# Kernel optimization log

Hardware: AMD Instinct MI355X
Metric: run time of the kernel (lower is better)

The kernel has to match this reference:

```python
"""Hybrid bidirectional encoder layer (parallel gated branches), applied to two request batches with the same weights.

Inputs:  x_prompt (BATCH, SEQ, D_MODEL), x_sample (DEC_BATCH, DEC_SEQ, D_MODEL), plus weights.
Outputs: (y_prompt (BATCH, SEQ, D_MODEL), y_sample (DEC_BATCH, DEC_SEQ, D_MODEL)).

Per layer:
  h = RMSNorm(x); z = h @ W_in  (one combined projection, columns split into
      [sgu_u | sgu_v | q | k | v | gate_A | gate_B])
  branch A: chunked spatial gating unit  u * (W_s[g] v_chunk + b[g])  (full 128x128 per group, bidirectional)
  branch B: banded windowed GQA (|i-j| <= 128) with QK-norm, T5 relative bias, per-head sink logit
  x = x + (sigmoid(gate_A) * A + sigmoid(gate_B) * B) @ W_o
  x = x + relu(RMSNorm(x) @ W1)^2 @ W2
"""
import math
import jax, jax.numpy as jnp
from jax import lax

D_MODEL = 1024
BATCH = 8
SEQ = 4096
DEPTH = 1
DEC_BATCH = 8
DEC_SEQ = 8192

CHUNK = 128
SGU_WIDTH = D_MODEL
SGU_GROUPS = 8
SGU_GROUP_DIM = SGU_WIDTH // SGU_GROUPS
N_HEADS = 8
N_KV_HEADS = 2
HEAD_DIM = D_MODEL // N_HEADS
Q_PER_KV = N_HEADS // N_KV_HEADS
WINDOW = 128
BLOCK = 128
N_BUCKETS = 32
MAX_DISTANCE = 128
D_FF = 4 * D_MODEL
EPS = 1e-6
NEG_INF = -1e30
SPLITS = [SGU_WIDTH,
          2 * SGU_WIDTH,
          2 * SGU_WIDTH + N_HEADS * HEAD_DIM,
          2 * SGU_WIDTH + (N_HEADS + N_KV_HEADS) * HEAD_DIM,
          2 * SGU_WIDTH + (N_HEADS + 2 * N_KV_HEADS) * HEAD_DIM,
          2 * SGU_WIDTH + (N_HEADS + 2 * N_KV_HEADS) * HEAD_DIM + D_MODEL]
IN_COLS = SPLITS[-1] + D_MODEL


def rms_norm(x, g):
    xf = x.astype(jnp.float32)
    y = xf * lax.rsqrt(jnp.mean(xf * xf, axis=-1, keepdims=True) + EPS)
    return (y * g.astype(jnp.float32)).astype(x.dtype)


def t5_bucket(rel):
    nb = N_BUCKETS // 2
    max_exact = nb // 2
    ret = jnp.where(rel > 0, nb, 0)
    n = jnp.abs(rel)
    nf = jnp.maximum(n, 1).astype(jnp.float32)
    large = max_exact + (jnp.log(nf / max_exact) / math.log(MAX_DISTANCE / max_exact)
                         * (nb - max_exact)).astype(jnp.int32)
    large = jnp.minimum(large, nb - 1)
    return ret + jnp.where(n < max_exact, n, large)


def sgu_mixer(u, v, g_norm, w_s, b_s):
    B, S, _ = u.shape
    u = jax.nn.gelu(u)
    v = rms_norm(jax.nn.gelu(v), g_norm)
    vc = v.reshape(B, S // CHUNK, CHUNK, SGU_GROUPS, SGU_GROUP_DIM)
    mixed = jnp.einsum('gpq,bnqgc->bnpgc', w_s, vc) + b_s.T[None, None, :, :, None]
    return u * mixed.reshape(B, S, SGU_WIDTH)


def band_blocks(t):
    B, S, K, D = t.shape
    nblk = S // BLOCK
    tp = jnp.pad(t, ((0, 0), (BLOCK, BLOCK), (0, 0), (0, 0))).reshape(B, nblk + 2, BLOCK, K, D)
    return jnp.concatenate([tp[:, :-2], tp[:, 1:-1], tp[:, 2:]], axis=2)


def window_attention(q, k, v, q_g, k_g, sink, rel_bias):
    B, S, _ = q.shape
    nblk = S // BLOCK
    q = rms_norm(q.reshape(B, S, N_HEADS, HEAD_DIM), q_g)
    k = rms_norm(k.reshape(B, S, N_KV_HEADS, HEAD_DIM), k_g)
    v = v.reshape(B, S, N_KV_HEADS, HEAD_DIM)
    qb = q.reshape(B, nblk, BLOCK, N_KV_HEADS, Q_PER_KV, HEAD_DIM)
    kb = band_blocks(k)
    vb = band_blocks(v)
    s = jnp.einsum('bnpkgd,bnrkd->bnkgpr', qb, kb).astype(jnp.float32) * (HEAD_DIM ** -0.5)
    p_idx = jnp.arange(BLOCK, dtype=jnp.int32)[:, None]
    r_idx = jnp.arange(3 * BLOCK, dtype=jnp.int32)[None, :]
    rel = r_idx - BLOCK - p_idx
    bias = rel_bias.astype(jnp.float32)[t5_bucket(rel)]
    bias = jnp.transpose(bias, (2, 0, 1)).reshape(N_KV_HEADS, Q_PER_KV, BLOCK, 3 * BLOCK)
    in_window = jnp.abs(rel) <= WINDOW
    key_pos = (jnp.arange(nblk, dtype=jnp.int32)[:, None] - 1) * BLOCK + r_idx
    in_range = (key_pos >= 0) & (key_pos < S)
    mask = in_window[None, :, :] & in_range[:, None, :]
    s = jnp.where(mask[None, :, None, None, :, :], s + bias[None, None], NEG_INF)
    sink_l = sink.astype(jnp.float32).reshape(N_KV_HEADS, Q_PER_KV)[None, None, :, :, None, None]
    m = jnp.maximum(jnp.max(s, axis=-1, keepdims=True), sink_l)
    e = jnp.exp(s - m)
    probs = e / (jnp.sum(e, axis=-1, keepdims=True) + jnp.exp(sink_l - m))
    o = jnp.einsum('bnkgpr,bnrkd->bnpkgd', probs.astype(vb.dtype), vb)
    return o.reshape(B, S, N_HEADS * HEAD_DIM)


def encoder_layer(x, rel_bias, norm1_g, w_in, sgu_g, w_s, b_s, q_g, k_g, sink, w_o,
                  norm2_g, w_ff1, w_ff2):
    h = rms_norm(x, norm1_g)
    z = h @ w_in
    u, v, q, k, vv, ga, gb = jnp.split(z, SPLITS, axis=-1)
    ya = sgu_mixer(u, v, sgu_g, w_s, b_s)
    yb = window_attention(q, k, vv, q_g, k_g, sink, rel_bias)
    merged = jax.nn.sigmoid(ga) * ya + jax.nn.sigmoid(gb) * yb
    x = x + merged @ w_o
    h2 = rms_norm(x, norm2_g)
    return x + jnp.square(jax.nn.relu(h2 @ w_ff1)) @ w_ff2


def setup_inputs(seed: int = 0) -> dict:
    key = jax.random.key(seed)
    ks = jax.random.split(key, 16)
    f32 = jnp.float32
    nrm = lambda k, shape, s: jax.random.normal(k, shape, f32) * s
    return {
        "x_prompt": nrm(ks[0], (BATCH, SEQ, D_MODEL), 1.0),
        "x_sample": nrm(ks[1], (DEC_BATCH, DEC_SEQ, D_MODEL), 1.0),
        "rel_bias": nrm(ks[2], (N_BUCKETS, N_HEADS), 0.5),
        "norm1_g": 1.0 + nrm(ks[3], (DEPTH, D_MODEL), 0.02),
        "w_in": nrm(ks[4], (DEPTH, D_MODEL, IN_COLS), D_MODEL ** -0.5),
        "sgu_norm_g": 1.0 + nrm(ks[5], (DEPTH, SGU_WIDTH), 0.02),
        "w_spatial": nrm(ks[6], (DEPTH, SGU_GROUPS, CHUNK, CHUNK), CHUNK ** -0.5),
        "b_spatial": 1.0 + nrm(ks[7], (DEPTH, SGU_GROUPS, CHUNK), 0.02),
        "q_norm_g": 1.0 + nrm(ks[8], (DEPTH, HEAD_DIM), 0.02),
        "k_norm_g": 1.0 + nrm(ks[9], (DEPTH, HEAD_DIM), 0.02),
        "sink_logit": nrm(ks[10], (DEPTH, N_HEADS), 0.5),
        "w_o": nrm(ks[11], (DEPTH, D_MODEL, D_MODEL), D_MODEL ** -0.5),
        "norm2_g": 1.0 + nrm(ks[12], (DEPTH, D_MODEL), 0.02),
        "w_ff1": nrm(ks[13], (DEPTH, D_MODEL, D_FF), D_MODEL ** -0.5),
        "w_ff2": nrm(ks[14], (DEPTH, D_FF, D_MODEL), D_FF ** -0.5),
    }


def reference(x_prompt, x_sample, rel_bias, norm1_g, w_in, sgu_norm_g, w_spatial, b_spatial,
              q_norm_g, k_norm_g, sink_logit, w_o, norm2_g, w_ff1, w_ff2):
    def trunk(x):
        for l in range(DEPTH):
            x = encoder_layer(x, rel_bias, norm1_g[l], w_in[l], sgu_norm_g[l], w_spatial[l],
                              b_spatial[l], q_norm_g[l], k_norm_g[l], sink_logit[l], w_o[l],
                              norm2_g[l], w_ff1[l], w_ff2[l])
        return x
    y_prompt = trunk(x_prompt)
    y_sample = trunk(x_sample)
    return (y_prompt, y_sample)
```

## Files before the change

kernel.hip:

```cpp
#include <hip/hip_runtime.h>
#include <hip/hip_cooperative_groups.h>
#include <cstdio>
namespace cg = cooperative_groups;

#define LAS __attribute__((address_space(3)))
typedef unsigned short bf16_t;
typedef short bf16x8 __attribute__((ext_vector_type(8)));
typedef float f32x4 __attribute__((ext_vector_type(4)));
typedef float f32x16 __attribute__((ext_vector_type(16)));
typedef unsigned u32x4 __attribute__((ext_vector_type(4)));
typedef unsigned u32x2 __attribute__((ext_vector_type(2)));

#ifndef PROBE_DUP
#define PROBE_DUP -1
#endif
#ifndef N_LAUNCHES
#define N_LAUNCHES 1
#endif

constexpr int MP = 8 * 4096, MS = 8 * 8192, MTOK = MP + MS;
constexpr int DM = 1024, NIN = 5632, DFF = 4096;
constexpr float EPS = 1e-6f;
constexpr float LOG2E = 1.4426950408889634f;
constexpr size_t MiB = 1u << 20;
// ... 6 lines not shown
constexpr size_t WS_HID = 224 * MiB;
constexpr size_t WS_PART = 992 * MiB;
constexpr size_t WS_END = 1000 * MiB;
constexpr size_t DO_H = 0, DO_GVT = 192 * MiB;

constexpr int KT_PITCH = 272, VT_PITCH = 264;
constexpr int R_KT = 0, R_VT = 34816, R_GV = 68608;
constexpr int EX_WAVE = 17408, EX_T2 = 8704;
constexpr int R_TB = 139264, TB_N = 320, R_RSTD = R_TB + 8 * TB_N * 4, R_RED = R_RSTD + 512;
constexpr int LDS_BYTES = 155648;
static_assert(R_RED + 4096 <= LDS_BYTES, "lds map");

__device__ __forceinline__ unsigned cvt_pk_bf16(float lo, float hi) { unsigned r; asm volatile("v_cvt_pk_bf16_f32 %0, %1, %2" : "=v"(r) : "v"(lo), "v"(hi)); return r; }
__device__ __forceinline__ float bf_lo(unsigned w) { return __uint_as_float(w << 16); }
__device__ __forceinline__ float bf_hi(unsigned w) { return __uint_as_float(w & 0xffff0000u); }
__device__ __forceinline__ float gelu_tanh(float x) { const float t = x * (1.0f + 0.044715f * x * x) * (-2.302208198f); return x * __builtin_amdgcn_rcpf(1.0f + __builtin_amdgcn_exp2f(t)); }
__device__ __forceinline__ float sigmoidf(float x) { return __builtin_amdgcn_rcpf(1.0f + __builtin_amdgcn_exp2f(-LOG2E * x)); }

namespace pg8 {
constexpr int BM = 256, BK = 64, HALF = 128, HTB = HALF * BK * 2, STAGE_BYTES = 8 * HTB, NXCD = 8, WGM = 8;
__host__ __device__ __forceinline__ int lds_byte(int r, int c) { const int st = (r >> 4) * 2 + (c >> 5), rr = r & 15, cc = c & 31, ob = rr * 64 + cc * 2; return st * 1024 + (ob ^ (((ob >> 9) & 1) << 5)); }
__host__ __device__ __forceinline__ void stage_rc(int b, int& R, int& C) { const int st = b / 1024, sb = b % 1024, swz = sb ^ (((sb >> 9) & 1) << 5); R = (st >> 1) * 16 + swz / 64; C = (st & 1) * 32 + (swz % 64) / 2; }
__host__ __device__ __forceinline__ int perm32(int rho) { const int n = rho >> 4, i = rho & 15; return 8 * (i >> 2) + 4 * n + (i & 3); }
struct Unit { int pm, pn; };
struct StaticOrder {
    int nM, nN, nwg, G, c;
    __device__ void init(int M, int N, int G_, int c_) { nM = M / BM; nN = N / BM; nwg = nM * nN; G = G_; c = c_; }
    __device__ bool next(int i, Unit& u) const {
        const long L = (long)i * G + c; if (L >= nwg) return false;
        int wgid = (int)L; { const int q = nwg / NXCD, r = nwg % NXCD, xcd = wgid % NXCD, off = wgid / NXCD; wgid = (xcd < r ? xcd * (q + 1) : r * (q + 1) + (xcd - r) * q) + off; }
// ... 95 lines not shown
#undef PG8_WAIT_V
#undef PG8_WAIT_L
#undef PG8_BAR
#undef PG8_SCHED
}
}
using pg8::Unit;

struct Args { const float* in[15]; float* out; unsigned char* ws; int ph_lo, ph_hi; };
enum { I_XP = 0, I_XS, I_RELB, I_N1G, I_WIN, I_SGUG, I_WS, I_BS, I_QG, I_KG, I_SINK, I_WO, I_N2G, I_W1, I_W2 };

struct P1Ptrs { const bf16_t* H; const bf16_t* Wt;
    __device__ __forceinline__ void get(const Unit& u, const char*& a, const char*& b) const {
        const char* hp = (const char*)H + (size_t)u.pm * 512 * DM; const char* wp = (const char*)Wt + (size_t)u.pn * 512 * DM;
        if (u.pn < 17) { a = hp; b = wp; } else { a = wp; b = hp; } } };
struct EpiP1 {
    unsigned char* ws; unsigned char* dout;
    __device__ __forceinline__ void operator()(const f32x4 (&acc)[2][2][4][2], const Unit& u, int ui, int wr, int wc, int fr, int fq) const {
        bf16_t* base; size_t ld; int row0, col0, act;
        const int pn = u.pn;
        if (pn < 4)       { base = (bf16_t*)(ws + WS_U);  ld = DM;  row0 = u.pm * 256; col0 = pn * 256;        act = 1; }
        else if (pn < 8)  { base = (bf16_t*)(ws + WS_Q);  ld = DM;  row0 = u.pm * 256; col0 = (pn - 4) * 256;  act = 0; }
        else if (pn < 9)  { base = (bf16_t*)(ws + WS_K);  ld = 256; row0 = u.pm * 256; col0 = 0;               act = 0; }
        else if (pn < 13) { base = (bf16_t*)(ws + WS_SA); ld = DM;  row0 = u.pm * 256; col0 = (pn - 9) * 256;  act = 2; }
        else if (pn < 17) { base = (bf16_t*)(ws + WS_SB); ld = DM;  row0 = u.pm * 256; col0 = (pn - 13) * 256; act = 2; }
        else if (pn < 21) { base = (bf16_t*)(dout + DO_GVT); ld = MTOK; row0 = (pn - 17) * 256; col0 = u.pm * 256; act = 1; }
        else              { base = (bf16_t*)(ws + WS_VT); ld = MTOK; row0 = 0; col0 = u.pm * 256; act = 0; }
        const int r0 = row0 + wr * 64 + fr, c0 = col0 + wc * 32 + 8 * fq;
#pragma unroll
        for (int ai = 0; ai < 2; ++ai)
#pragma unroll
            for (int m = 0; m < 4; ++m) { bf16_t* rowp = base + (size_t)(r0 + ai * 128 + m * 16) * ld + c0;
#pragma unroll
                for (int bj = 0; bj < 2; ++bj) { f32x4 v0 = acc[ai][bj][m][0], v1 = acc[ai][bj][m][1];
                    if (act == 1) {
#pragma unroll
                        for (int j = 0; j < 4; ++j) { v0[j] = gelu_tanh(v0[j]); v1[j] = gelu_tanh(v1[j]); } }
                    else if (act == 2) {
#pragma unroll
                        for (int j = 0; j < 4; ++j) { v0[j] = sigmoidf(v0[j]); v1[j] = sigmoidf(v1[j]); } }
                    u32x4 w; w.x = cvt_pk_bf16(v0[0], v0[1]); w.y = cvt_pk_bf16(v0[2], v0[3]); w.z = cvt_pk_bf16(v1[0], v1[1]); w.w = cvt_pk_bf16(v1[2], v1[3]);
                    *(u32x4*)(rowp + bj * 128) = w; } }
    }
};
struct EpiWo {
    const float* xp; const float* xs; bf16_t* xb; float* part;
    __device__ __forceinline__ void operator()(const f32x4 (&acc)[2][2][4][2], const Unit& u, int ui, int wr, int wc, int fr, int fq) const {
        const int row0 = u.pm * 256 + wr * 64 + fr, col0 = u.pn * 256 + wc * 32 + 8 * fq;
        const float* xb0 = (u.pm * 256 < MP) ? xp : xs - (size_t)MP * DM;
#pragma unroll
        for (int ai = 0; ai < 2; ++ai) {
            f32x4 xv[4][2][2];
#pragma unroll
            for (int m = 0; m < 4; ++m)
#pragma unroll
                for (int bj = 0; bj < 2; ++bj) { const float* p = xb0 + (size_t)(row0 + ai * 128 + m * 16) * DM + col0 + bj * 128; xv[m][bj][0] = *(const f32x4*)p; xv[m][bj][1] = *(const f32x4*)(p + 4); }
#pragma unroll
            for (int m = 0; m < 4; ++m) { const int row = row0 + ai * 128 + m * 16; const size_t off = (size_t)row * DM + col0; float ss = 0.f;
#pragma unroll
                for (int bj = 0; bj < 2; ++bj) {
                    const f32x4 v0 = acc[ai][bj][m][0] + xv[m][bj][0], v1 = acc[ai][bj][m][1] + xv[m][bj][1];
                    u32x4 w; w.x = cvt_pk_bf16(v0[0], v0[1]); w.y = cvt_pk_bf16(v0[2], v0[3]); w.z = cvt_pk_bf16(v1[0], v1[1]); w.w = cvt_pk_bf16(v1[2], v1[3]);
                    *(u32x4*)(xb + off + bj * 128) = w;
                    ss += (v0[0] * v0[0] + v0[1] * v0[1]) + (v0[2] * v0[2] + v0[3] * v0[3]) + (v1[0] * v1[0] + v1[1] * v1[1]) + (v1[2] * v1[2] + v1[3] * v1[3]); }
                ss += __shfl_xor(ss, 16); ss += __shfl_xor(ss, 32);
                if (fq == 0) part[(size_t)row * 16 + u.pn * 4 + wc] = ss; }
        }
    }
};
struct EpiFF1 {
    bf16_t* hid;
    __device__ __forceinline__ void operator()(const f32x4 (&acc)[2][2][4][2], const Unit& u, int ui, int wr, int wc, int fr, int fq) const {
        const int row0 = u.pm * 256 + wr * 64 + fr, col0 = u.pn * 256 + wc * 32 + 8 * fq;
#pragma unroll
        for (int ai = 0; ai < 2; ++ai)
#pragma unroll
            for (int m = 0; m < 4; ++m) { bf16_t* rowp = hid + (size_t)(row0 + ai * 128 + m * 16) * DFF + col0;
#pragma unroll
                for (int bj = 0; bj < 2; ++bj) { f32x4 v0 = acc[ai][bj][m][0], v1 = acc[ai][bj][m][1];
#pragma unroll
// ... 14 lines not shown
            for (int m = 0; m < 4; ++m)
#pragma unroll
                for (int bj = 0; bj < 2; ++bj) xv[ai][m][bj] = *(const u32x4*)(xb + (size_t)(u.pm * 256 + rl0 + ai * 128 + m * 16) * DM + col0 + bj * 128);
#pragma unroll
        for (int ai = 0; ai < 2; ++ai)
#pragma unroll
            for (int m = 0; m < 4; ++m) { const int rl = rl0 + ai * 128 + m * 16; float* rowp = out + (size_t)(u.pm * 256 + rl) * DM + col0;
                const float r2 = tab[ui * 256 + rl];
#pragma unroll
                for (int bj = 0; bj < 2; ++bj) { const u32x4 x = xv[ai][m][bj];
                    const f32x4 x0 = {bf_lo(x.x), bf_hi(x.x), bf_lo(x.y), bf_hi(x.y)}, x1 = {bf_lo(x.z), bf_hi(x.z), bf_lo(x.w), bf_hi(x.w)};
                    *(f32x4*)(rowp + bj * 128) = acc[ai][bj][m][0] * r2 + x0; *(f32x4*)(rowp + bj * 128 + 4) = acc[ai][bj][m][1] * r2 + x1; } }
    }
};

__device__ __forceinline__ void p0_transpose_item(const float* W, int ldw, int ncols, const float* kscale, bf16_t* WT, int K, int row_off, LAS float* scr, int item, int lane) {
    const int nblk = ncols / 32, kb = item / nblk, nb = item % nblk, k0 = 64 * kb, n0 = 32 * nb;
#pragma unroll 8
    for (int i = 0; i < 32; ++i) { const int kk = 2 * i + (lane >> 5); float v = W[(size_t)(k0 + kk) * ldw + n0 + (lane & 31)]; if (kscale) v *= kscale[k0 + kk]; scr[kk * 33 + (lane & 31)] = v; }
    asm volatile("s_waitcnt lgkmcnt(0)" ::: "memory");
    const int c = lane & 7;
#pragma unroll
    for (int j = 0; j < 4; ++j) { const int n = (lane >> 3) + 8 * j; const LAS float* s = scr + (8 * c) * 33 + n;
        u32x4 o; o.x = cvt_pk_bf16(s[0 * 33], s[1 * 33]); o.y = cvt_pk_bf16(s[2 * 33], s[3 * 33]); o.z = cvt_pk_bf16(s[4 * 33], s[5 * 33]); o.w = cvt_pk_bf16(s[6 * 33], s[7 * 33]);
        *(u32x4*)(WT + (size_t)(row_off + n0 + n) * K + k0 + 8 * c) = o; }
    asm volatile("s_waitcnt lgkmcnt(0)" ::: "memory");
}
__device__ __forceinline__ float wave_sum(float v) {
#pragma unroll
    for (int o = 1; o < 64; o <<= 1) v += __shfl_xor(v, o);
    return v;
}
__device__ __forceinline__ void p0_phase(LAS unsigned char* lds, const Args& a, int vcu, int G, int wave, int lane) {
    LAS float* scr = (LAS float*)(lds + wave * 16384);
    const int gw = vcu * 8 + wave, NGW = G * 8;
    bf16_t* Wt = (bf16_t*)(a.ws + WS_WT);
    const float* win = a.in[I_WIN];
    constexpr int SEG_SRC[7] = {0, 2048, 3072, 3584, 4608, 1024, 3328};
    constexpr int SEG_N[7]   = {1024, 1024, 256, 1024, 1024, 1024, 256};
    constexpr int SEG_DST[7] = {0, 1024, 2048, 2304, 3328, 4352, 5376};
    constexpr int I_IN = 16 * (NIN / 32), I_O = 16 * 32, I_1 = 16 * (DFF / 32), I_2 = 64 * 32;
    for (int it = gw; it < I_IN + I_O + I_1 + I_2; it += NGW) {
        int r = it;
        if (r < I_IN) {
            int src = 0, n = 1024, dst = 0, base = 0, rb = 0; bool found = false;
#pragma unroll
            for (int s = 0; s < 7; ++s) { const int cnt = 16 * (SEG_N[s] / 32); if (!found && r < base + cnt) { found = true; src = SEG_SRC[s]; n = SEG_N[s]; dst = SEG_DST[s]; rb = r - base; } base += cnt; }
            p0_transpose_item(win + src, NIN, n, nullptr, Wt, DM, dst, scr, rb, lane); continue; }
        r -= I_IN;
        if (r < I_O) { p0_transpose_item(a.in[I_WO], DM, DM, nullptr, (bf16_t*)(a.ws + WS_WOT), DM, 0, scr, r, lane); continue; } r -= I_O;
        if (r < I_1) { p0_transpose_item(a.in[I_W1], DFF, DFF, a.in[I_N2G], (bf16_t*)(a.ws + WS_W1T), DM, 0, scr, r, lane); continue; } r -= I_1;
        p0_transpose_item(a.in[I_W2], DM, DM, nullptr, (bf16_t*)(a.ws + WS_W2T), DFF, 0, scr, r, lane);
    }
    bf16_t* H = (bf16_t*)((unsigned char*)a.out + DO_H);
    const f32x4* g4 = (const f32x4*)a.in[I_N1G] + lane;
    f32x4 g[4];
#pragma unroll
    for (int j = 0; j < 4; ++j) g[j] = g4[64 * j];
    for (int m = gw; m < MTOK; m += NGW) {
        const float* xrow = (m < MP) ? a.in[I_XP] + (size_t)m * DM : a.in[I_XS] + (size_t)(m - MP) * DM;
        const f32x4* xr = (const f32x4*)xrow + lane;
        f32x4 v[4]; float s = 0.f;
#pragma unroll
        for (int j = 0; j < 4; ++j) { v[j] = xr[64 * j]; s += (v[j].x * v[j].x + v[j].y * v[j].y) + (v[j].z * v[j].z + v[j].w * v[j].w); }
        const float rstd = __builtin_amdgcn_rsqf(wave_sum(s) * (1.f / DM) + EPS);
        u32x2* o8 = (u32x2*)(H + (size_t)m * DM) + lane;
#pragma unroll
// ... 5 lines not shown
    const int n = rel < 0 ? -rel : rel; int b = rel > 0 ? 16 : 0;
    if (n < 8) return b + n;
    int k = (n >= 12) + (n >= 16) + (n >= 23) + (n >= 32) + (n >= 46) + (n >= 64) + (n >= 91);
    return b + 8 + k;
}
__device__ __forceinline__ u32x4 ldg16(const void* ubase, unsigned voff) { return *(const u32x4*)((const char*)ubase + voff); }
__device__ __forceinline__ void p2_unit_info(int unit, int& tok0, int& kb_lo, int& kb_hi) {
    tok0 = unit * 128; int n, nblk; if (unit < MP / 128) { n = unit & 31; nblk = 32; } else { n = (unit - MP / 128) & 63; nblk = 64; }
    kb_lo = (n > 0) ? -1 : 0; kb_hi = (n < nblk - 1) ? 1 : 0;
}
__device__ __forceinline__ void p2_phase(LAS unsigned char* lds, const Args& a, int vcu, int G, bf16_t* Mout) {
    const int tid = threadIdx.x, wave = __builtin_amdgcn_readfirstlane(tid >> 6), lane = tid & 63, c = lane & 31, h = lane >> 5;
    const int qt = wave & 3, hsel = wave >> 2;
    const bf16_t* Qg = (const bf16_t*)(a.ws + WS_Q); const bf16_t* Kg = (const bf16_t*)(a.ws + WS_K); const bf16_t* VTg = (const bf16_t*)(a.ws + WS_VT);
    const bf16_t* GVTg = (const bf16_t*)((unsigned char*)a.out + DO_GVT);
    const bf16_t* Ug = (const bf16_t*)(a.ws + WS_U); const bf16_t* SAg = (const bf16_t*)(a.ws + WS_SA); const bf16_t* SBg = (const bf16_t*)(a.ws + WS_SB);
    LAS float* tb = (LAS float*)(lds + R_TB); LAS float* rstd_l = (LAS float*)(lds + R_RSTD); LAS float* red = (LAS float*)(lds + R_RED);
    constexpr int NU = MTOK / 128;
    for (int i = tid; i < 8 * TB_N; i += 512) { const int hd = i / TB_N, rel = (i % TB_N) - 160; const int ar = rel < 0 ? -rel : rel;
        tb[i] = (ar <= 128) ? a.in[I_RELB][t5_bucket(rel) * 8 + hd] * LOG2E : -1e30f; }
    if (vcu >= NU) { __syncthreads(); return; }
    const int srow = tid >> 4, sch = tid & 15;
    const f32x4 kg0 = *(const f32x4*)(a.in[I_KG] + sch * 8), kg1 = *(const f32x4*)(a.in[I_KG] + sch * 8 + 4);
    u32x4 Kraw[4], Vraw[4];
    const unsigned offK = (unsigned)(srow * 256 + sch * 8) * 2u, offV = (unsigned)(srow * MTOK + sch * 8) * 2u;
    const unsigned offGV = (unsigned)((lane >> 4) * MTOK + (((lane & 15) ^ ((4 * wave + (lane >> 4)) & 15)) * 8)) * 2u;
    const unsigned offQ = (unsigned)(c * DM + 8 * h) * 2u, offP0 = (unsigned)((tid >> 4) * MTOK + 8 * (tid & 15)) * 2u, offC = (unsigned)((lane >> 4) * DM + (lane & 15) * 8) * 2u;
#define P2_PREFETCH(u_tok0, u_pr, u_kb) do { const int _kt0 = (u_tok0) + (u_kb) * 128, _kvh = (u_pr) >> 1; \
        const char* _kb0 = (const char*)(Kg + (size_t)_kt0 * 256 + _kvh * 128); const char* _vb0 = (const char*)(VTg + (size_t)(_kvh * 128) * MTOK + _kt0); \
        _Pragma("unroll") for (int i = 0; i < 4; ++i) Kraw[i] = ldg16(_kb0 + (size_t)i * (32 * 256 * 2), offK); \
        _Pragma("unroll") for (int i = 0; i < 4; ++i) Vraw[i] = ldg16(_vb0 + (size_t)i * ((size_t)32 * MTOK * 2), offV); } while (0)
    { int t0_, lo_, hi_; p2_unit_info(vcu, t0_, lo_, hi_); P2_PREFETCH(t0_, 0, lo_); }
    for (int unit = vcu; unit < NU; unit += G) {
        int tok0, kb_lo, kb_hi; p2_unit_info(unit, tok0, kb_lo, kb_hi);
        {
            float ss[8];
#pragma unroll
            for (int e = 0; e < 8; ++e) ss[e] = 0.f;
#pragma unroll 8
            for (int i = 0; i < 32; ++i) { const u32x4 w = ldg16((const char*)(GVTg + tok0) + (size_t)i * ((size_t)32 * MTOK * 2), offP0);
#pragma unroll
                for (int e = 0; e < 4; ++e) { const float lo = bf_lo(w[e]), hi = bf_hi(w[e]); ss[2 * e] += lo * lo; ss[2 * e + 1] += hi * hi; } }
#pragma unroll
            for (int e = 0; e < 8; ++e) { ss[e] += __shfl_xor(ss[e], 16); ss[e] += __shfl_xor(ss[e], 32); }
            __syncthreads();
            if (lane < 16) {
#pragma unroll
                for (int e = 0; e < 8; ++e) red[wave * 128 + lane * 8 + e] = ss[e]; }
            __syncthreads();
            if (tid < 128) { float s = 0.f;
#pragma unroll
                for (int w = 0; w < 8; ++w) s += red[w * 128 + tid];
                rstd_l[tid] = __builtin_amdgcn_rsqf(s * (1.0f / 1024.0f) + EPS); }
        }
        for (int pr = 0; pr < 4; ++pr) {
        const int hd = 2 * pr + hsel;
        bf16x8 Qf[8]; f32x16 O[4]; float m_run, l_run;
        {
            const char* qb = (const char*)(Qg + (size_t)(tok0 + 32 * qt) * DM + hd * 128); u32x4 raw[8]; float ss = 0.f;
#pragma unroll
            for (int s = 0; s < 8; ++s) raw[s] = ldg16(qb + 32 * s, offQ);
#pragma unroll
            for (int s = 0; s < 8; ++s)
#pragma unroll
                for (int e = 0; e < 4; ++e) { const float lo = bf_lo(raw[s][e]), hi = bf_hi(raw[s][e]); ss += lo * lo + hi * hi; }
            ss += __shfl_xor(ss, 32);
            const float sc = __builtin_amdgcn_rsqf(ss * (1.0f / 128.0f) + EPS) * (0.08838834764831845f * LOG2E);
            const float* qg = a.in[I_QG] + 8 * h;
#pragma unroll
            for (int s = 0; s < 8; ++s) { const f32x4 g0 = *(const f32x4*)(qg + 16 * s), g1 = *(const f32x4*)(qg + 16 * s + 4); u32x4 w;
                w.x = cvt_pk_bf16(bf_lo(raw[s][0]) * sc * g0[0], bf_hi(raw[s][0]) * sc * g0[1]); w.y = cvt_pk_bf16(bf_lo(raw[s][1]) * sc * g0[2], bf_hi(raw[s][1]) * sc * g0[3]);
                w.z = cvt_pk_bf16(bf_lo(raw[s][2]) * sc * g1[0], bf_hi(raw[s][2]) * sc * g1[1]); w.w = cvt_pk_bf16(bf_lo(raw[s][3]) * sc * g1[2], bf_hi(raw[s][3]) * sc * g1[3]);
                Qf[s] = __builtin_bit_cast(bf16x8, w); }
            m_run = a.in[I_SINK][hd] * LOG2E; l_run = (h == 0) ? 1.0f : 0.0f;
#pragma unroll
            for (int dt = 0; dt < 4; ++dt)
#pragma unroll
                for (int i = 0; i < 16; ++i) O[dt][i] = 0.f;
        }
        for (int kb = kb_lo; kb <= kb_hi; ++kb) {
        asm volatile("s_waitcnt vmcnt(0)" ::: "memory");
        __syncthreads();
#pragma unroll
        for (int i = 0; i < 4; ++i) { const u32x4 w = Kraw[i]; float v[8]; float ss = 0.f;
#pragma unroll
            for (int e = 0; e < 4; ++e) { v[2 * e] = bf_lo(w[e]); v[2 * e + 1] = bf_hi(w[e]); ss += v[2 * e] * v[2 * e] + v[2 * e + 1] * v[2 * e + 1]; }
            ss += __shfl_xor(ss, 1); ss += __shfl_xor(ss, 2); ss += __shfl_xor(ss, 4); ss += __shfl_xor(ss, 8);
            const float sc = __builtin_amdgcn_rsqf(ss * (1.0f / 128.0f) + EPS);
            u32x4 o; o.x = cvt_pk_bf16(v[0] * sc * kg0[0], v[1] * sc * kg0[1]); o.y = cvt_pk_bf16(v[2] * sc * kg0[2], v[3] * sc * kg0[3]);
            o.z = cvt_pk_bf16(v[4] * sc * kg1[0], v[5] * sc * kg1[1]); o.w = cvt_pk_bf16(v[6] * sc * kg1[2], v[7] * sc * kg1[3]);
            *(LAS u32x4*)(lds + R_KT + (srow + 32 * i) * KT_PITCH + sch * 16) = o; }
#pragma unroll
        for (int i = 0; i < 4; ++i) { const u32x4 w = Vraw[i]; LAS u32x2* p = (LAS u32x2*)(lds + R_VT + (srow + 32 * i) * VT_PITCH + sch * 16); p[0] = (u32x2){w.x, w.y}; p[1] = (u32x2){w.z, w.w}; }
        if (kb == kb_lo) {
#pragma unroll
            for (int i = 0; i < 8; ++i) {
                __builtin_amdgcn_global_load_lds((const unsigned*)((const char*)(GVTg + (size_t)(pr * 256 + 32 * i + 4 * wave) * MTOK + tok0) + offGV), (LAS unsigned*)(lds + R_GV + (32 * i + 4 * wave) * 256), 16, 0, 0); } }
        int nunit = unit, npr = pr, nkb = kb + 1, ntok0 = tok0, nkb_lo = kb_lo, nkb_hi = kb_hi;
        if (nkb > kb_hi) { npr = pr + 1; if (npr == 4) { npr = 0; nunit = unit + G; if (nunit < NU) p2_unit_info(nunit, ntok0, nkb_lo, nkb_hi); } nkb = nkb_lo; }
        const bool has_next = nunit < NU;
        if (has_next) P2_PREFETCH(ntok0, npr, nkb);
        __syncthreads();
        {
            const int kt_lo = (kb < 0) ? qt : 0, kt_hi = (kb > 0) ? qt : 3;
            for (int kt = kt_lo; kt <= kt_hi; ++kt) {
                f32x16 s;
#pragma unroll
                for (int i = 0; i < 16; ++i) s[i] = 0.f;
#pragma unroll
                for (int s8 = 0; s8 < 8; ++s8) { const bf16x8 kf = *(const LAS bf16x8*)(lds + R_KT + (32 * kt + c) * KT_PITCH + (16 * s8 + 8 * h) * 2);
                    s = __builtin_amdgcn_mfma_f32_32x32x16_bf16(kf, Qf[s8], s, 0, 0, 0); }
                __builtin_amdgcn_sched_barrier(0);
                const LAS float* tbp = tb + hd * TB_N + (kb * 128 + 32 * kt + 4 * h - 32 * qt - c + 160);
                float mx = -3.0e38f;
#pragma unroll
                for (int i = 0; i < 16; ++i) { s[i] += tbp[8 * (i >> 2) + (i & 3)]; mx = fmaxf(mx, s[i]); }
                mx = fmaxf(mx, __shfl_xor(mx, 32));
                const float m_new = fmaxf(m_run, mx), alpha = __builtin_amdgcn_exp2f(m_run - m_new); m_run = m_new;
                float ls = 0.f;
#pragma unroll
                for (int i = 0; i < 16; ++i) { s[i] = __builtin_amdgcn_exp2f(s[i] - m_new); ls += s[i]; }
                l_run = l_run * alpha + ls;
                if (__builtin_amdgcn_ballot_w64(alpha != 1.0f) != 0ull) {
#pragma unroll
                    for (int dt = 0; dt < 4; ++dt)
#pragma unroll
                        for (int i = 0; i < 16; ++i) O[dt][i] *= alpha; }
                bf16x8 Pf[2];
#pragma unroll
                for (int s2 = 0; s2 < 2; ++s2) { u32x4 w; w.x = cvt_pk_bf16(s[8 * s2 + 0], s[8 * s2 + 1]); w.y = cvt_pk_bf16(s[8 * s2 + 2], s[8 * s2 + 3]);
                    w.z = cvt_pk_bf16(s[8 * s2 + 4], s[8 * s2 + 5]); w.w = cvt_pk_bf16(s[8 * s2 + 6], s[8 * s2 + 7]); Pf[s2] = __builtin_bit_cast(bf16x8, w); }
                __builtin_amdgcn_sched_barrier(0);
#pragma unroll
                for (int dt = 0; dt < 4; ++dt) {
                    if (dt == 2) __builtin_amdgcn_sched_barrier(0);
#pragma unroll
                    for (int s2 = 0; s2 < 2; ++s2) { const LAS unsigned char* vp = lds + R_VT + (32 * dt + c) * VT_PITCH + (32 * kt + 16 * s2 + 4 * h) * 2;
                        const u32x2 lo = *(const LAS u32x2*)vp, hi = *(const LAS u32x2*)(vp + 16);
                        const u32x4 w = {lo.x, lo.y, hi.x, hi.y};
                        O[dt] = __builtin_amdgcn_mfma_f32_32x32x16_bf16(__builtin_bit_cast(bf16x8, w), Pf[s2], O[dt], 0, 0, 0); } }
                __builtin_amdgcn_sched_barrier(0);
            }
        }
        }
        {
            const float inv = __builtin_amdgcn_rcpf(l_run + __shfl_xor(l_run, 32));
            u32x2 t2[4][4];
#pragma unroll
            for (int dt = 0; dt < 4; ++dt)
#pragma unroll
                for (int g4 = 0; g4 < 4; ++g4) { t2[dt][g4].x = cvt_pk_bf16(O[dt][4 * g4] * inv, O[dt][4 * g4 + 1] * inv); t2[dt][g4].y = cvt_pk_bf16(O[dt][4 * g4 + 2] * inv, O[dt][4 * g4 + 3] * inv); }
            bf16x8 Wf[8];
            { const float* wrow = a.in[I_WS] + (size_t)(hd * 128 + 32 * qt + c) * 128 + 8 * h;
#pragma unroll
              for (int s8 = 0; s8 < 8; ++s8) { const f32x4 w0 = *(const f32x4*)(wrow + 16 * s8), w1 = *(const f32x4*)(wrow + 16 * s8 + 4);
                  const f32x4 r0 = *(const LAS f32x4*)(rstd_l + 16 * s8 + 8 * h), r1 = *(const LAS f32x4*)(rstd_l + 16 * s8 + 8 * h + 4);
                  u32x4 w; w.x = cvt_pk_bf16(w0[0] * r0[0], w0[1] * r0[1]); w.y = cvt_pk_bf16(w0[2] * r0[2], w0[3] * r0[3]);
                  w.z = cvt_pk_bf16(w1[0] * r1[0], w1[1] * r1[1]); w.w = cvt_pk_bf16(w1[2] * r1[2], w1[3] * r1[3]); Wf[s8] = __builtin_bit_cast(bf16x8, w); } }
            const float bsp = a.in[I_BS][hd * 128 + 32 * qt + c];
            u32x2 t1[4][4];
#pragma unroll
            for (int ct = 0; ct < 4; ++ct) { f32x16 acc;
#pragma unroll
                for (int i = 0; i < 16; ++i) acc[i] = 0.f;
#pragma unroll
                for (int s8 = 0; s8 < 8; ++s8) { const int grow = hsel * 128 + 32 * ct + c; const bf16x8 gf = *(const LAS bf16x8*)(lds + R_GV + grow * 256 + (((2 * s8 + h) ^ (grow & 15)) * 16));
                    acc = __builtin_amdgcn_mfma_f32_32x32x16_bf16(gf, Wf[s8], acc, 0, 0, 0); }
#pragma unroll
                for (int g4 = 0; g4 < 4; ++g4) { const f32x4 gn = *(const f32x4*)(a.in[I_SGUG] + hd * 128 + 32 * ct + 8 * g4 + 4 * h);
                    t1[ct][g4].x = cvt_pk_bf16(acc[4 * g4] * gn[0] + bsp, acc[4 * g4 + 1] * gn[1] + bsp); t1[ct][g4].y = cvt_pk_bf16(acc[4 * g4 + 2] * gn[2] + bsp, acc[4 * g4 + 3] * gn[3] + bsp); } }
            const int tl0 = lane >> 4, ch8 = lane & 15;
            const size_t gu0 = ((size_t)(tok0 + 32 * qt) * DM + hd * 128) * 2;
            __syncthreads();
            LAS unsigned char* ex = lds + wave * EX_WAVE;
#pragma unroll
            for (int ct = 0; ct < 4; ++ct)
#pragma unroll
                for (int g4 = 0; g4 < 4; ++g4) { const int off = c * KT_PITCH + (32 * ct + 8 * g4 + 4 * h) * 2;
                    *(LAS u32x2*)(ex + off) = t1[ct][g4]; *(LAS u32x2*)(ex + EX_T2 + off) = t2[ct][g4]; }
            asm volatile("s_waitcnt lgkmcnt(0)" ::: "memory");
#pragma unroll 1
            for (int bt = 0; bt < 2; ++bt) {
                u32x4 cu[4], ca[4], cb[4];
#pragma unroll
                for (int k = 0; k < 4; ++k) { const size_t go = gu0 + (size_t)(16 * bt + 4 * k) * DM * 2; cu[k] = ldg16((const char*)Ug + go, offC); ca[k] = ldg16((const char*)SAg + go, offC); cb[k] = ldg16((const char*)SBg + go, offC); }
#pragma unroll
                for (int k = 0; k < 4; ++k) { const int tl = tl0 + 4 * k + 16 * bt;
                    const u32x4 a1 = *(const LAS u32x4*)(ex + tl * KT_PITCH + ch8 * 16), a2 = *(const LAS u32x4*)(ex + EX_T2 + tl * KT_PITCH + ch8 * 16);
                    u32x4 o;
#pragma unroll
                    for (int e = 0; e < 4; ++e) {
                        const float lo = bf_lo(ca[k][e]) * (bf_lo(cu[k][e]) * bf_lo(a1[e])) + bf_lo(cb[k][e]) * bf_lo(a2[e]);
                        const float hi = bf_hi(ca[k][e]) * (bf_hi(cu[k][e]) * bf_hi(a1[e])) + bf_hi(cb[k][e]) * bf_hi(a2[e]);
                        o[e] = cvt_pk_bf16(lo, hi); }
                    *(u32x4*)((char*)Mout + gu0 + (size_t)(4 * k + 16 * bt) * DM * 2 + offC) = o; }
            }
        }
        }
    }
#undef P2_PREFETCH
    __syncthreads();
}


__global__ void __launch_bounds__(512, 2) fwd_megakernel(Args a) {
    extern __shared__ __attribute__((aligned(16))) unsigned char shm[];
    LAS unsigned char* lds = (LAS unsigned char*)shm;
    const int tid = threadIdx.x, lane = tid & 63, wave = __builtin_amdgcn_readfirstlane(tid >> 6);
// ... 72 lines not shown
```

Before: 3.472 ms.

## Fuse gelu(u)*sigmoid(gateA) in projection epilogue, precompute SGU norms, DPP reductions

The weight transpose now interleaves the u and gate_A columns so one projection tile holds both. Its epilogue writes gelu(u)*sigmoid(gate_A) as a single tensor, dropping the separate SA buffer and one global load stream in the mixing phase. The gelu(v) epilogue also writes per-token partial sums of squares, so phase 2 no longer re-reads the whole GVT to compute the SGU RMSNorm. Cross-lane reductions switch from shuffles to DPP and permlane swaps, the U/SB loads are issued earlier to overlap the LDS exchange, and the K-loop vmcnt wait is relaxed. The risks are extra partial-sum traffic, possible ordering issues from the relaxed wait, and a fragile column remap.

New measurement: 3.345 ms. 1.04x faster.

```diff
diff --git a/kernel.hip b/kernel.hip
--- a/kernel.hip
+++ b/kernel.hip
@@ -44,6 +44,16 @@
 __device__ __forceinline__ unsigned cvt_pk_bf16(float lo, float hi) { unsigned r; asm volatile("v_cvt_pk_bf16_f32 %0, %1, %2" : "=v"(r) : "v"(lo), "v"(hi)); return r; }
 __device__ __forceinline__ float bf_lo(unsigned w) { return __uint_as_float(w << 16); }
 __device__ __forceinline__ float bf_hi(unsigned w) { return __uint_as_float(w & 0xffff0000u); }
+typedef float f32x2 __attribute__((ext_vector_type(2)));
+template <int CTRL> __device__ __forceinline__ float dpp(float x) { return __builtin_bit_cast(float, __builtin_amdgcn_mov_dpp(__builtin_bit_cast(int, x), CTRL, 0xf, 0xf, true)); }
+__device__ __forceinline__ float row16_sum(float x) { x += dpp<0xB1>(x); x += dpp<0x4E>(x); x += dpp<0x141>(x); x += dpp<0x128>(x); return x; }
+__device__ __forceinline__ float x16_sum(float x) { auto s = __builtin_amdgcn_permlane16_swap(__float_as_uint(x), __float_as_uint(x), false, false); return __uint_as_float(s[0]) + __uint_as_float(s[1]); }
+__device__ __forceinline__ float x32_sum(float x) { auto s = __builtin_amdgcn_permlane32_swap(__float_as_uint(x), __float_as_uint(x), false, false); return __uint_as_float(s[0]) + __uint_as_float(s[1]); }
+__device__ __forceinline__ float x32_max(float x) { auto s = __builtin_amdgcn_permlane32_swap(__float_as_uint(x), __float_as_uint(x), false, false); return fmaxf(__uint_as_float(s[0]), __uint_as_float(s[1])); }
+__device__ __forceinline__ f32x2 gelu2(f32x2 x) { const f32x2 u = x * x, p = u * (0.044715f * -2.302208198f) + (-2.302208198f), t = x * p; f32x2 e; e.x = __builtin_amdgcn_exp2f(t.x); e.y = __builtin_amdgcn_exp2f(t.y);
+    const f32x2 d = e + 1.0f; f32x2 r; r.x = __builtin_amdgcn_rcpf(d.x); r.y = __builtin_amdgcn_rcpf(d.y); return x * r; }
+__device__ __forceinline__ f32x2 sigmoid2(f32x2 x) { const f32x2 t = x * (-LOG2E); f32x2 e; e.x = __builtin_amdgcn_exp2f(t.x); e.y = __builtin_amdgcn_exp2f(t.y);
+    const f32x2 d = e + 1.0f; f32x2 r; r.x = __builtin_amdgcn_rcpf(d.x); r.y = __builtin_amdgcn_rcpf(d.y); return r; }
 __device__ __forceinline__ float gelu_tanh(float x) { const float t = x * (1.0f + 0.044715f * x * x) * (-2.302208198f); return x * __builtin_amdgcn_rcpf(1.0f + __builtin_amdgcn_exp2f(t)); }
 __device__ __forceinline__ float sigmoidf(float x) { return __builtin_amdgcn_rcpf(1.0f + __builtin_amdgcn_exp2f(-LOG2E * x)); }
 
@@ -169,17 +179,40 @@
     __device__ __forceinline__ void get(const Unit& u, const char*& a, const char*& b) const {
         const char* hp = (const char*)H + (size_t)u.pm * 512 * DM; const char* wp = (const char*)Wt + (size_t)u.pn * 512 * DM;
         if (u.pn < 17) { a = hp; b = wp; } else { a = wp; b = hp; } } };
+__device__ __forceinline__ u32x4 pack8(f32x4 v0, f32x4 v1) { u32x4 w; w.x = cvt_pk_bf16(v0[0], v0[1]); w.y = cvt_pk_bf16(v0[2], v0[3]); w.z = cvt_pk_bf16(v1[0], v1[1]); w.w = cvt_pk_bf16(v1[2], v1[3]); return w; }
+__device__ __forceinline__ f32x4 gelu4(f32x4 v) { const f32x2 a = gelu2((f32x2){v[0], v[1]}), b = gelu2((f32x2){v[2], v[3]}); return (f32x4){a.x, a.y, b.x, b.y}; }
+__device__ __forceinline__ f32x4 sigmoid4(f32x4 v) { const f32x2 a = sigmoid2((f32x2){v[0], v[1]}), b = sigmoid2((f32x2){v[2], v[3]}); return (f32x4){a.x, a.y, b.x, b.y}; }
 struct EpiP1 {
     unsigned char* ws; unsigned char* dout;
     __device__ __forceinline__ void operator()(const f32x4 (&acc)[2][2][4][2], const Unit& u, int ui, int wr, int wc, int fr, int fq) const {
+        const int pn = u.pn;
+        if (pn < 8) {
+            bf16_t* base = (bf16_t*)(ws + WS_U) + (size_t)(u.pm * 256 + wr * 64 + fr) * DM + pn * 128 + wc * 32 + 8 * fq;
+#pragma unroll
+            for (int ai = 0; ai < 2; ++ai)
+#pragma unroll
+                for (int m = 0; m < 4; ++m) {
+                    const f32x4 g0 = gelu4(acc[ai][0][m][0]) * sigmoid4(acc[ai][1][m][0]), g1 = gelu4(acc[ai][0][m][1]) * sigmoid4(acc[ai][1][m][1]);
+                    *(u32x4*)(base + (size_t)(ai * 128 + m * 16) * DM) = pack8(g0, g1); }
+            return; }
+        if (pn >= 17 && pn < 21) {
+            bf16_t* base = (bf16_t*)(dout + DO_GVT) + (size_t)((pn - 17) * 256 + wr * 64 + fr) * MTOK + u.pm * 256 + wc * 32 + 8 * fq;
+            float* pp = (float*)(ws + WS_PART) + (size_t)(u.pm * 256 + wc * 32 + 8 * fq) * 8 + (pn - 17) * 2 + wr;
+#pragma unroll
+            for (int bj = 0; bj < 2; ++bj) { f32x4 sq0 = {0.f, 0.f, 0.f, 0.f}, sq1 = {0.f, 0.f, 0.f, 0.f};
+#pragma unroll
+                for (int ai = 0; ai < 2; ++ai)
+#pragma unroll
+                    for (int m = 0; m < 4; ++m) { const f32x4 g0 = gelu4(acc[ai][bj][m][0]), g1 = gelu4(acc[ai][bj][m][1]);
+                        sq0 += g0 * g0; sq1 += g1 * g1;
+                        *(u32x4*)(base + (size_t)(ai * 128 + m * 16) * MTOK + bj * 128) = pack8(g0, g1); }
+#pragma unroll
+                for (int j = 0; j < 4; ++j) { const float t0 = row16_sum(sq0[j]), t1 = row16_sum(sq1[j]); if (fr == 0) { pp[(size_t)(bj * 128 + j) * 8] = t0; pp[(size_t)(bj * 128 + 4 + j) * 8] = t1; } } }
+            return; }
         bf16_t* base; size_t ld; int row0, col0, act;
-        const int pn = u.pn;
-        if (pn < 4)       { base = (bf16_t*)(ws + WS_U);  ld = DM;  row0 = u.pm * 256; col0 = pn * 256;        act = 1; }
-        else if (pn < 8)  { base = (bf16_t*)(ws + WS_Q);  ld = DM;  row0 = u.pm * 256; col0 = (pn - 4) * 256;  act = 0; }
-        else if (pn < 9)  { base = (bf16_t*)(ws + WS_K);  ld = 256; row0 = u.pm * 256; col0 = 0;               act = 0; }
-        else if (pn < 13) { base = (bf16_t*)(ws + WS_SA); ld = DM;  row0 = u.pm * 256; col0 = (pn - 9) * 256;  act = 2; }
+        if (pn < 12)      { base = (bf16_t*)(ws + WS_Q);  ld = DM;  row0 = u.pm * 256; col0 = (pn - 8) * 256;  act = 0; }
+        else if (pn < 13) { base = (bf16_t*)(ws + WS_K);  ld = 256; row0 = u.pm * 256; col0 = 0;               act = 0; }
         else if (pn < 17) { base = (bf16_t*)(ws + WS_SB); ld = DM;  row0 = u.pm * 256; col0 = (pn - 13) * 256; act = 2; }
-        else if (pn < 21) { base = (bf16_t*)(dout + DO_GVT); ld = MTOK; row0 = (pn - 17) * 256; col0 = u.pm * 256; act = 1; }
         else              { base = (bf16_t*)(ws + WS_VT); ld = MTOK; row0 = 0; col0 = u.pm * 256; act = 0; }
         const int r0 = row0 + wr * 64 + fr, c0 = col0 + wc * 32 + 8 * fq;
 #pragma unroll
@@ -188,14 +221,8 @@
             for (int m = 0; m < 4; ++m) { bf16_t* rowp = base + (size_t)(r0 + ai * 128 + m * 16) * ld + c0;
 #pragma unroll
                 for (int bj = 0; bj < 2; ++bj) { f32x4 v0 = acc[ai][bj][m][0], v1 = acc[ai][bj][m][1];
-                    if (act == 1) {
-#pragma unroll
-                        for (int j = 0; j < 4; ++j) { v0[j] = gelu_tanh(v0[j]); v1[j] = gelu_tanh(v1[j]); } }
-                    else if (act == 2) {
-#pragma unroll
-                        for (int j = 0; j < 4; ++j) { v0[j] = sigmoidf(v0[j]); v1[j] = sigmoidf(v1[j]); } }
-                    u32x4 w; w.x = cvt_pk_bf16(v0[0], v0[1]); w.y = cvt_pk_bf16(v0[2], v0[3]); w.z = cvt_pk_bf16(v1[0], v1[1]); w.w = cvt_pk_bf16(v1[2], v1[3]);
-                    *(u32x4*)(rowp + bj * 128) = w; } }
+                    if (act == 2) { v0 = sigmoid4(v0); v1 = sigmoid4(v1); }
+                    *(u32x4*)(rowp + bj * 128) = pack8(v0, v1); } }
     }
 };
 struct EpiWo {
@@ -218,7 +245,7 @@
                     u32x4 w; w.x = cvt_pk_bf16(v0[0], v0[1]); w.y = cvt_pk_bf16(v0[2], v0[3]); w.z = cvt_pk_bf16(v1[0], v1[1]); w.w = cvt_pk_bf16(v1[2], v1[3]);
                     *(u32x4*)(xb + off + bj * 128) = w;
                     ss += (v0[0] * v0[0] + v0[1] * v0[1]) + (v0[2] * v0[2] + v0[3] * v0[3]) + (v1[0] * v1[0] + v1[1] * v1[1]) + (v1[2] * v1[2] + v1[3] * v1[3]); }
-                ss += __shfl_xor(ss, 16); ss += __shfl_xor(ss, 32);
+                ss = x32_sum(x16_sum(ss));
                 if (fq == 0) part[(size_t)row * 16 + u.pn * 4 + wc] = ss; }
         }
     }
@@ -263,43 +290,39 @@
     }
 };
 
-__device__ __forceinline__ void p0_transpose_item(const float* W, int ldw, int ncols, const float* kscale, bf16_t* WT, int K, int row_off, LAS float* scr, int item, int lane) {
-    const int nblk = ncols / 32, kb = item / nblk, nb = item % nblk, k0 = 64 * kb, n0 = 32 * nb;
+__device__ __forceinline__ void p0_transpose_blk(const float* W, int ldw, const float* kscale, bf16_t* WT, int K, int k0, int n0src, int n0dst, LAS float* scr, int lane) {
 #pragma unroll 8
-    for (int i = 0; i < 32; ++i) { const int kk = 2 * i + (lane >> 5); float v = W[(size_t)(k0 + kk) * ldw + n0 + (lane & 31)]; if (kscale) v *= kscale[k0 + kk]; scr[kk * 33 + (lane & 31)] = v; }
+    for (int i = 0; i < 32; ++i) { const int kk = 2 * i + (lane >> 5); float v = W[(size_t)(k0 + kk) * ldw + n0src + (lane & 31)]; if (kscale) v *= kscale[k0 + kk]; scr[kk * 33 + (lane & 31)] = v; }
     asm volatile("s_waitcnt lgkmcnt(0)" ::: "memory");
     const int c = lane & 7;
 #pragma unroll
     for (int j = 0; j < 4; ++j) { const int n = (lane >> 3) + 8 * j; const LAS float* s = scr + (8 * c) * 33 + n;
         u32x4 o; o.x = cvt_pk_bf16(s[0 * 33], s[1 * 33]); o.y = cvt_pk_bf16(s[2 * 33], s[3 * 33]); o.z = cvt_pk_bf16(s[4 * 33], s[5 * 33]); o.w = cvt_pk_bf16(s[6 * 33], s[7 * 33]);
-        *(u32x4*)(WT + (size_t)(row_off + n0 + n) * K + k0 + 8 * c) = o; }
+        *(u32x4*)(WT + (size_t)(n0dst + n) * K + k0 + 8 * c) = o; }
     asm volatile("s_waitcnt lgkmcnt(0)" ::: "memory");
 }
-__device__ __forceinline__ float wave_sum(float v) {
-#pragma unroll
-    for (int o = 1; o < 64; o <<= 1) v += __shfl_xor(v, o);
-    return v;
-}
+__device__ __forceinline__ int win_src_col(int d) {
+    if (d < 2048) { const int j = d >> 8, w = d & 255; return w < 128 ? 128 * j + w : 3584 + 128 * j + (w - 128); }
+    if (d < 3072) return 2048 + (d - 2048);
+    if (d < 3328) return 3072 + (d - 3072);
+    if (d < 4352) return 4608 + (d - 3328);
+    if (d < 5376) return 1024 + (d - 4352);
+    return 3328 + (d - 5376);
+}
+__device__ __forceinline__ float wave_sum(float v) { return x32_sum(x16_sum(row16_sum(v))); }
 __device__ __forceinline__ void p0_phase(LAS unsigned char* lds, const Args& a, int vcu, int G, int wave, int lane) {
     LAS float* scr = (LAS float*)(lds + wave * 16384);
     const int gw = vcu * 8 + wave, NGW = G * 8;
     bf16_t* Wt = (bf16_t*)(a.ws + WS_WT);
     const float* win = a.in[I_WIN];
-    constexpr int SEG_SRC[7] = {0, 2048, 3072, 3584, 4608, 1024, 3328};
-    constexpr int SEG_N[7]   = {1024, 1024, 256, 1024, 1024, 1024, 256};
-    constexpr int SEG_DST[7] = {0, 1024, 2048, 2304, 3328, 4352, 5376};
     constexpr int I_IN = 16 * (NIN / 32), I_O = 16 * 32, I_1 = 16 * (DFF / 32), I_2 = 64 * 32;
     for (int it = gw; it < I_IN + I_O + I_1 + I_2; it += NGW) {
         int r = it;
-        if (r < I_IN) {
-            int src = 0, n = 1024, dst = 0, base = 0, rb = 0; bool found = false;
-#pragma unroll
-            for (int s = 0; s < 7; ++s) { const int cnt = 16 * (SEG_N[s] / 32); if (!found && r < base + cnt) { found = true; src = SEG_SRC[s]; n = SEG_N[s]; dst = SEG_DST[s]; rb = r - base; } base += cnt; }
-            p0_transpose_item(win + src, NIN, n, nullptr, Wt, DM, dst, scr, rb, lane); continue; }
+        if (r < I_IN) { const int kb = r / (NIN / 32), nb = r % (NIN / 32); p0_transpose_blk(win, NIN, nullptr, Wt, DM, 64 * kb, win_src_col(32 * nb), 32 * nb, scr, lane); continue; }
         r -= I_IN;
-        if (r < I_O) { p0_transpose_item(a.in[I_WO], DM, DM, nullptr, (bf16_t*)(a.ws + WS_WOT), DM, 0, scr, r, lane); continue; } r -= I_O;
-        if (r < I_1) { p0_transpose_item(a.in[I_W1], DFF, DFF, a.in[I_N2G], (bf16_t*)(a.ws + WS_W1T), DM, 0, scr, r, lane); continue; } r -= I_1;
-        p0_transpose_item(a.in[I_W2], DM, DM, nullptr, (bf16_t*)(a.ws + WS_W2T), DFF, 0, scr, r, lane);
+        if (r < I_O) { const int kb = r / 32, nb = r % 32; p0_transpose_blk(a.in[I_WO], DM, nullptr, (bf16_t*)(a.ws + WS_WOT), DM, 64 * kb, 32 * nb, 32 * nb, scr, lane); continue; } r -= I_O;
+        if (r < I_1) { const int kb = r / 128, nb = r % 128; p0_transpose_blk(a.in[I_W1], DFF, a.in[I_N2G], (bf16_t*)(a.ws + WS_W1T), DM, 64 * kb, 32 * nb, 32 * nb, scr, lane); continue; } r -= I_1;
+        { const int kb = r / 32, nb = r % 32; p0_transpose_blk(a.in[I_W2], DM, nullptr, (bf16_t*)(a.ws + WS_W2T), DFF, 64 * kb, 32 * nb, 32 * nb, scr, lane); }
     }
     bf16_t* H = (bf16_t*)((unsigned char*)a.out + DO_H);
     const f32x4* g4 = (const f32x4*)a.in[I_N1G] + lane;
@@ -335,7 +358,7 @@
     const int qt = wave & 3, hsel = wave >> 2;
     const bf16_t* Qg = (const bf16_t*)(a.ws + WS_Q); const bf16_t* Kg = (const bf16_t*)(a.ws + WS_K); const bf16_t* VTg = (const bf16_t*)(a.ws + WS_VT);
     const bf16_t* GVTg = (const bf16_t*)((unsigned char*)a.out + DO_GVT);
-    const bf16_t* Ug = (const bf16_t*)(a.ws + WS_U); const bf16_t* SAg = (const bf16_t*)(a.ws + WS_SA); const bf16_t* SBg = (const bf16_t*)(a.ws + WS_SB);
+    const bf16_t* Ug = (const bf16_t*)(a.ws + WS_U); const bf16_t* SBg = (const bf16_t*)(a.ws + WS_SB);
     LAS float* tb = (LAS float*)(lds + R_TB); LAS float* rstd_l = (LAS float*)(lds + R_RSTD); LAS float* red = (LAS float*)(lds + R_RED);
     constexpr int NU = MTOK / 128;
     for (int i = tid; i < 8 * TB_N; i += 512) { const int hd = i / TB_N, rel = (i % TB_N) - 160; const int ar = rel < 0 ? -rel : rel;
@@ -355,24 +378,9 @@
     for (int unit = vcu; unit < NU; unit += G) {
         int tok0, kb_lo, kb_hi; p2_unit_info(unit, tok0, kb_lo, kb_hi);
         {
-            float ss[8];
-#pragma unroll
-            for (int e = 0; e < 8; ++e) ss[e] = 0.f;
-#pragma unroll 8
-            for (int i = 0; i < 32; ++i) { const u32x4 w = ldg16((const char*)(GVTg + tok0) + (size_t)i * ((size_t)32 * MTOK * 2), offP0);
-#pragma unroll
-                for (int e = 0; e < 4; ++e) { const float lo = bf_lo(w[e]), hi = bf_hi(w[e]); ss[2 * e] += lo * lo; ss[2 * e + 1] += hi * hi; } }
-#pragma unroll
-            for (int e = 0; e < 8; ++e) { ss[e] += __shfl_xor(ss[e], 16); ss[e] += __shfl_xor(ss[e], 32); }
             __syncthreads();
-            if (lane < 16) {
-#pragma unroll
-                for (int e = 0; e < 8; ++e) red[wave * 128 + lane * 8 + e] = ss[e]; }
-            __syncthreads();
-            if (tid < 128) { float s = 0.f;
-#pragma unroll
-                for (int w = 0; w < 8; ++w) s += red[w * 128 + tid];
-                rstd_l[tid] = __builtin_amdgcn_rsqf(s * (1.0f / 1024.0f) + EPS); }
+            if (tid < 128) { const f32x4* pp = (const f32x4*)((const float*)(a.ws + WS_PART) + (size_t)(tok0 + tid) * 8); const f32x4 p0 = pp[0], p1 = pp[1];
+                rstd_l[tid] = __builtin_amdgcn_rsqf((((p0[0] + p0[1]) + (p0[2] + p0[3])) + ((p1[0] + p1[1]) + (p1[2] + p1[3]))) * (1.0f / 1024.0f) + EPS); }
         }
         for (int pr = 0; pr < 4; ++pr) {
         const int hd = 2 * pr + hsel;
@@ -385,7 +393,7 @@
             for (int s = 0; s < 8; ++s)
 #pragma unroll
                 for (int e = 0; e < 4; ++e) { const float lo = bf_lo(raw[s][e]), hi = bf_hi(raw[s][e]); ss += lo * lo + hi * hi; }
-            ss += __shfl_xor(ss, 32);
+            ss = x32_sum(ss);
             const float sc = __builtin_amdgcn_rsqf(ss * (1.0f / 128.0f) + EPS) * (0.08838834764831845f * LOG2E);
             const float* qg = a.in[I_QG] + 8 * h;
 #pragma unroll
@@ -400,13 +408,13 @@
                 for (int i = 0; i < 16; ++i) O[dt][i] = 0.f;
         }
         for (int kb = kb_lo; kb <= kb_hi; ++kb) {
-        asm volatile("s_waitcnt vmcnt(0)" ::: "memory");
+        if (kb == kb_lo + 1) asm volatile("s_waitcnt vmcnt(0)" ::: "memory");
         __syncthreads();
 #pragma unroll
         for (int i = 0; i < 4; ++i) { const u32x4 w = Kraw[i]; float v[8]; float ss = 0.f;
 #pragma unroll
             for (int e = 0; e < 4; ++e) { v[2 * e] = bf_lo(w[e]); v[2 * e + 1] = bf_hi(w[e]); ss += v[2 * e] * v[2 * e] + v[2 * e + 1] * v[2 * e + 1]; }
-            ss += __shfl_xor(ss, 1); ss += __shfl_xor(ss, 2); ss += __shfl_xor(ss, 4); ss += __shfl_xor(ss, 8);
+            ss = row16_sum(ss);
             const float sc = __builtin_amdgcn_rsqf(ss * (1.0f / 128.0f) + EPS);
             u32x4 o; o.x = cvt_pk_bf16(v[0] * sc * kg0[0], v[1] * sc * kg0[1]); o.y = cvt_pk_bf16(v[2] * sc * kg0[2], v[3] * sc * kg0[3]);
             o.z = cvt_pk_bf16(v[4] * sc * kg1[0], v[5] * sc * kg1[1]); o.w = cvt_pk_bf16(v[6] * sc * kg1[2], v[7] * sc * kg1[3]);
@@ -436,7 +444,7 @@
                 float mx = -3.0e38f;
 #pragma unroll
                 for (int i = 0; i < 16; ++i) { s[i] += tbp[8 * (i >> 2) + (i & 3)]; mx = fmaxf(mx, s[i]); }
-                mx = fmaxf(mx, __shfl_xor(mx, 32));
+                mx = x32_max(mx);
                 const float m_new = fmaxf(m_run, mx), alpha = __builtin_amdgcn_exp2f(m_run - m_new); m_run = m_new;
                 float ls = 0.f;
 #pragma unroll
@@ -465,7 +473,7 @@
         }
         }
         {
-            const float inv = __builtin_amdgcn_rcpf(l_run + __shfl_xor(l_run, 32));
+            const float inv = __builtin_amdgcn_rcpf(x32_sum(l_run));
             u32x2 t2[4][4];
 #pragma unroll
             for (int dt = 0; dt < 4; ++dt)
@@ -492,6 +500,10 @@
                     t1[ct][g4].x = cvt_pk_bf16(acc[4 * g4] * gn[0] + bsp, acc[4 * g4 + 1] * gn[1] + bsp); t1[ct][g4].y = cvt_pk_bf16(acc[4 * g4 + 2] * gn[2] + bsp, acc[4 * g4 + 3] * gn[3] + bsp); } }
             const int tl0 = lane >> 4, ch8 = lane & 15;
             const size_t gu0 = ((size_t)(tok0 + 32 * qt) * DM + hd * 128) * 2;
+            __builtin_amdgcn_sched_barrier(0);
+            u32x4 cu[4], cb[4];
+#pragma unroll
+            for (int k = 0; k < 4; ++k) { const size_t go = gu0 + (size_t)(4 * k) * DM * 2; cu[k] = ldg16((const char*)Ug + go, offC); cb[k] = ldg16((const char*)SBg + go, offC); }
             __syncthreads();
             LAS unsigned char* ex = lds + wave * EX_WAVE;
 #pragma unroll
@@ -500,19 +512,20 @@
                 for (int g4 = 0; g4 < 4; ++g4) { const int off = c * KT_PITCH + (32 * ct + 8 * g4 + 4 * h) * 2;
                     *(LAS u32x2*)(ex + off) = t1[ct][g4]; *(LAS u32x2*)(ex + EX_T2 + off) = t2[ct][g4]; }
             asm volatile("s_waitcnt lgkmcnt(0)" ::: "memory");
-#pragma unroll 1
+#pragma unroll
             for (int bt = 0; bt < 2; ++bt) {
-                u32x4 cu[4], ca[4], cb[4];
-#pragma unroll
-                for (int k = 0; k < 4; ++k) { const size_t go = gu0 + (size_t)(16 * bt + 4 * k) * DM * 2; cu[k] = ldg16((const char*)Ug + go, offC); ca[k] = ldg16((const char*)SAg + go, offC); cb[k] = ldg16((const char*)SBg + go, offC); }
+                if (bt == 1) {
+#pragma unroll
+                    for (int k = 0; k < 4; ++k) { const size_t go = gu0 + (size_t)(16 + 4 * k) * DM * 2; cu[k] = ldg16((const char*)Ug + go, offC); cb[k] = ldg16((const char*)SBg + go, offC); } }
 #pragma unroll
                 for (int k = 0; k < 4; ++k) { const int tl = tl0 + 4 * k + 16 * bt;
+                    const u32x4 xu = cu[k], xb = cb[k];
                     const u32x4 a1 = *(const LAS u32x4*)(ex + tl * KT_PITCH + ch8 * 16), a2 = *(const LAS u32x4*)(ex + EX_T2 + tl * KT_PITCH + ch8 * 16);
                     u32x4 o;
 #pragma unroll
                     for (int e = 0; e < 4; ++e) {
-                        const float lo = bf_lo(ca[k][e]) * (bf_lo(cu[k][e]) * bf_lo(a1[e])) + bf_lo(cb[k][e]) * bf_lo(a2[e]);
-                        const float hi = bf_hi(ca[k][e]) * (bf_hi(cu[k][e]) * bf_hi(a1[e])) + bf_hi(cb[k][e]) * bf_hi(a2[e]);
+                        const float lo = bf_lo(xu[e]) * bf_lo(a1[e]) + bf_lo(xb[e]) * bf_lo(a2[e]);
+                        const float hi = bf_hi(xu[e]) * bf_hi(a1[e]) + bf_hi(xb[e]) * bf_hi(a2[e]);
                         o[e] = cvt_pk_bf16(lo, hi); }
                     *(u32x4*)((char*)Mout + gu0 + (size_t)(4 * k + 16 * bt) * DM * 2 + offC) = o; }
             }
```
